# Kernel tuning notes

Measured on AMD Instinct MI355X. Metric: run time of the kernel, lower is better.

The kernel has to match this reference:

```python
"""Hybrid decoder trunk: DEPTH post-norm (DeepNorm) layers, each a single mixer sub-layer with
parallel head groups: forgetting attention (FoX), chunkwise retention (RetNet) and stick-breaking
attention, all reading the same residual-stream input through one combined input projection,
each branch gated by SiLU(gate), concatenated over head groups into one output projection.

Inputs:
  x           (BATCH, SEQ, D_MODEL)
  w_in        (DEPTH, D_MODEL, 4*D_MIX + N_FOX_HEADS)   columns: [q | k | v | gate | forget-gate logits]
  b_fgate     (DEPTH, N_FOX_HEADS)
  ret_gn_gain (DEPTH, D_RET)
  w_out       (DEPTH, D_MIX, D_MODEL)
  ln_gain     (DEPTH, D_MODEL)
  ln_bias     (DEPTH, D_MODEL)
Output: (BATCH, SEQ, D_MODEL)
"""
import jax, jax.numpy as jnp
from jax import lax

D_MODEL = 1024
BATCH = 16
SEQ = 2048
DEPTH = 2

HEAD_DIM = 64
N_FOX_HEADS = 6
N_RET_HEADS = 6
N_SB_HEADS = 4
N_HEADS = N_FOX_HEADS + N_RET_HEADS + N_SB_HEADS
D_MIX = N_HEADS * HEAD_DIM
D_RET = N_RET_HEADS * HEAD_DIM
Q_BLOCK = 128
RET_CHUNK = 128
ROPE_BASE = 10000.0
LN_EPS = 1e-5
GN_EPS = 1e-5
DEEPNORM_ALPHA = (2 * DEPTH) ** 0.25
DEEPNORM_BETA = (8 * DEPTH) ** -0.25
FGATE_BIAS_MEAN = 3.0


def _layernorm(x, gain, bias):
    xf = x.astype(jnp.float32)
    mu = jnp.mean(xf, axis=-1, keepdims=True)
    var = jnp.mean(jnp.square(xf - mu), axis=-1, keepdims=True)
    return ((xf - mu) * lax.rsqrt(var + LN_EPS) * gain + bias).astype(x.dtype)


def _rotary(t, pos):
    half = t.shape[-1] // 2
    inv_freq = 1.0 / (ROPE_BASE ** (jnp.arange(half, dtype=jnp.float32) / half))
    ang = pos[:, None] * inv_freq[None, :]
    cos, sin = jnp.cos(ang), jnp.sin(ang)
    t1, t2 = t[..., :half], t[..., half:]
    return jnp.concatenate([t1 * cos - t2 * sin, t1 * sin + t2 * cos], axis=-1)


def _to_blocks(t, n_blocks, block):
    B, H = t.shape[0], t.shape[1]
    t = t.reshape((B, H, n_blocks, block) + t.shape[3:])
    return jnp.moveaxis(t, 2, 0)


def _from_blocks(o):
    nb, B, H, blk, d = o.shape
    return o.transpose(1, 0, 3, 2, 4).reshape(B, nb * blk, H * d)


def _fox_attention(q, k, v, c):
    B, H, S, d = q.shape
    nb = S // Q_BLOCK
    scale = d ** -0.5
    k_pos = jnp.arange(S)

    def block(args):
        qi, ci, i = args
        q_pos = i * Q_BLOCK + jnp.arange(Q_BLOCK)
        s = jnp.einsum('bhqd,bhkd->bhqk', qi, k).astype(jnp.float32) * scale
        s = s + ci[..., None] - c[:, :, None, :]
        s = jnp.where(k_pos[None, :] <= q_pos[:, None], s, -jnp.inf)
        p = jax.nn.softmax(s, axis=-1)
        return jnp.einsum('bhqk,bhkd->bhqd', p.astype(v.dtype), v)

    o = lax.map(block, (_to_blocks(q, nb, Q_BLOCK), _to_blocks(c, nb, Q_BLOCK), jnp.arange(nb)))
    return _from_blocks(o)


def _stick_breaking(q, k, v):
    B, H, S, d = q.shape
    nb = S // Q_BLOCK
    scale = d ** -0.5
    k_pos = jnp.arange(S)

    def block(args):
        qi, i = args
        q_pos = i * Q_BLOCK + jnp.arange(Q_BLOCK)
        z = jnp.einsum('bhqd,bhkd->bhqk', qi, k).astype(jnp.float32) * scale
        strict = k_pos[None, :] < q_pos[:, None]
        log_rem = jnp.where(strict, jax.nn.log_sigmoid(-z), 0.0)
        tail = lax.cumsum(log_rem, axis=3, reverse=True) - log_rem
        log_a = jax.nn.log_sigmoid(z) + tail
        a = jnp.where(strict, jnp.exp(log_a), 0.0)
        return jnp.einsum('bhqk,bhkd->bhqd', a.astype(v.dtype), v)

    o = lax.map(block, (_to_blocks(q, nb, Q_BLOCK), jnp.arange(nb)))
    return _from_blocks(o)


def _retention(q, k, v, gn_gain):
    B, H, S, d = q.shape
    C = RET_CHUNK
    nc = S // C
    pos = jnp.arange(S, dtype=jnp.float32)
    q = _rotary(q, pos)
    k = _rotary(k, pos) * (d ** -0.5)
    log_g = jnp.log(1.0 - 2.0 ** (-5.0 - jnp.arange(H, dtype=jnp.float32)))
    idx = jnp.arange(C, dtype=jnp.float32)
    diff = idx[:, None] - idx[None, :]
    intra_decay = jnp.where(diff >= 0, jnp.exp(jnp.maximum(diff, 0.0)[None] * log_g[:, None, None]), 0.0)
    query_decay = jnp.exp((idx[None, :] + 1.0) * log_g[:, None])
    key_decay = jnp.exp((C - 1.0 - idx[None, :]) * log_g[:, None])
    chunk_decay = jnp.exp(C * log_g)

    def step(state, inp):
        qc, kc, vc = inp
        scores = jnp.einsum('bhnd,bhmd->bhnm', qc, kc) * intra_decay
        o = jnp.einsum('bhnm,bhmv->bhnv', scores, vc)
        o = o + jnp.einsum('bhnd,bhdv->bhnv', qc, state) * query_decay[:, :, None]
        new_state = chunk_decay[:, None, None] * state + jnp.einsum(
            'bhmd,bhmv->bhdv', kc * key_decay[:, :, None], vc)
        return new_state, o

    state0 = jnp.zeros((B, H, d, d), jnp.float32)
    _, o = lax.scan(step, state0, (_to_blocks(q, nc, C), _to_blocks(k, nc, C), _to_blocks(v, nc, C)))
    o = o.transpose(1, 0, 3, 2, 4)
    o = o.reshape(B, S, H, d)
    mu = jnp.mean(o, axis=-1, keepdims=True)
    var = jnp.mean(jnp.square(o - mu), axis=-1, keepdims=True)
    o = (o - mu) * lax.rsqrt(var + GN_EPS) * gn_gain.astype(jnp.float32).reshape(H, d)
    return o.reshape(B, S, H * d)


def _hybrid_layer(x, w_in, b_fgate, gn_gain, w_out, ln_gain, ln_bias):
    B, S, _ = x.shape
    proj = jnp.einsum('bsd,de->bse', x, w_in)
    q = proj[..., :D_MIX]
    k = proj[..., D_MIX:2 * D_MIX]
    v = proj[..., 2 * D_MIX:3 * D_MIX]
    gate = proj[..., 3 * D_MIX:4 * D_MIX]
    f_logit = (proj[..., 4 * D_MIX:] + b_fgate).astype(jnp.float32)

    def heads(t):
        return t.reshape(B, S, N_HEADS, HEAD_DIM).transpose(0, 2, 1, 3)

    q, k, v = heads(q), heads(k), heads(v)
    f0, f1 = 0, N_FOX_HEADS
    r0, r1 = N_FOX_HEADS, N_FOX_HEADS + N_RET_HEADS

    c = lax.cumsum(jax.nn.log_sigmoid(f_logit), axis=1).transpose(0, 2, 1)
    o_fox = _fox_attention(q[:, f0:f1], k[:, f0:f1], v[:, f0:f1], c)
    o_ret = _retention(q[:, r0:r1].astype(jnp.float32), k[:, r0:r1].astype(jnp.float32),
                       v[:, r0:r1].astype(jnp.float32), gn_gain).astype(x.dtype)
    o_sb = _stick_breaking(q[:, r1:], k[:, r1:], v[:, r1:])

    y = jnp.concatenate([o_fox.astype(x.dtype), o_ret, o_sb.astype(x.dtype)], axis=-1) * jax.nn.silu(gate)
    out = jnp.einsum('bse,ed->bsd', y, w_out)
    return _layernorm(DEEPNORM_ALPHA * x + out, ln_gain, ln_bias)


def setup_inputs(seed: int = 0) -> dict:
    key = jax.random.key(seed)
    ks = jax.random.split(key, 10)
    std_in = D_MODEL ** -0.5
    x = jax.random.normal(ks[0], (BATCH, SEQ, D_MODEL), jnp.float32)
    w_qk = jax.random.normal(ks[1], (DEPTH, D_MODEL, 2 * D_MIX), jnp.float32) * std_in
    w_v = jax.random.normal(ks[2], (DEPTH, D_MODEL, D_MIX), jnp.float32) * (std_in * DEEPNORM_BETA)
    w_g = jax.random.normal(ks[3], (DEPTH, D_MODEL, D_MIX), jnp.float32) * std_in
    w_f = jax.random.normal(ks[4], (DEPTH, D_MODEL, N_FOX_HEADS), jnp.float32) * std_in
    w_in = jnp.concatenate([w_qk, w_v, w_g, w_f], axis=-1)
    b_fgate = FGATE_BIAS_MEAN + jax.random.normal(ks[5], (DEPTH, N_FOX_HEADS), jnp.float32)
    ret_gn_gain = 1.0 + 0.02 * jax.random.normal(ks[6], (DEPTH, D_RET), jnp.float32)
    w_out = jax.random.normal(ks[7], (DEPTH, D_MIX, D_MODEL), jnp.float32) * (D_MIX ** -0.5 * DEEPNORM_BETA)
    ln_gain = 1.0 + 0.02 * jax.random.normal(ks[8], (DEPTH, D_MODEL), jnp.float32)
    ln_bias = 0.02 * jax.random.normal(ks[9], (DEPTH, D_MODEL), jnp.float32)
    return {'x': x, 'w_in': w_in, 'b_fgate': b_fgate, 'ret_gn_gain': ret_gn_gain,
            'w_out': w_out, 'ln_gain': ln_gain, 'ln_bias': ln_bias}


def reference(x, w_in, b_fgate, ret_gn_gain, w_out, ln_gain, ln_bias):
    for layer in range(DEPTH):
        x = _hybrid_layer(x, w_in[layer], b_fgate[layer], ret_gn_gain[layer],
                          w_out[layer], ln_gain[layer], ln_bias[layer])
    return x
```

## Files before the change

### kernel.hip

```cpp
#include <hip/hip_runtime.h>
#include <hip/hip_cooperative_groups.h>
#include <cstdio>
#include <cstdint>
#include <cmath>
namespace cg = cooperative_groups;
namespace pg8 {
#define PG8_LAS __attribute__((address_space(3)))
typedef unsigned short bf16_t;
typedef short bf16x8 __attribute__((ext_vector_type(8)));
typedef float f32x4 __attribute__((ext_vector_type(4)));
typedef unsigned u32x4 __attribute__((ext_vector_type(4)));
constexpr int BM = 256, BK = 64, HALF = 128, HTB = HALF * BK * 2  , STAGE_BYTES = 8 * HTB, NXCD = 8, WGM = 8;

__host__ __device__ __forceinline__ int lds_byte(int r, int c) { const int st = (r >> 4) * 2 + (c >> 5), rr = r & 15, cc = c & 31, ob = rr * 64 + cc * 2; return st * 1024 + (ob ^ (((ob >> 9) & 1) << 5)); }
__host__ __device__ __forceinline__ void stage_rc(int b, int& R, int& C) { const int st = b / 1024, sb = b % 1024, swz = sb ^ (((sb >> 9) & 1) << 5); R = (st >> 1) * 16 + swz / 64; C = (st & 1) * 32 + (swz % 64) / 2; }
__host__ __device__ __forceinline__ int perm32(int rho) { const int n = rho >> 4, i = rho & 15; return 8 * (i >> 2) + 4 * n + (i & 3); }

struct Unit { int pm, pn; };
struct Gemm { const bf16_t* A; const bf16_t* Bt; int M, N, K; };

struct StaticOrder {
    int nM, nN, nwg, G, c;
    __host__ __device__ void init(int M, int N, int G_, int c_) { nM = M / BM; nN = N / BM; nwg = nM * nN; G = G_; c = c_; }
    __host__ __device__ bool next(int i, Unit& u) const {
        const long L = (long)i * G + c; if (L >= nwg) return false;
        int wgid = (int)L; { const int q = nwg / NXCD, r = nwg % NXCD, xcd = wgid % NXCD, off = wgid / NXCD; wgid = (xcd < r ? xcd * (q + 1) : r * (q + 1) + (xcd - r) * q) + off; }
        const int nig = WGM * nN, gid = wgid / nig, fm = gid * WGM, gsz = (nM - fm) < WGM ? (nM - fm) : WGM;
        u.pm = fm + ((wgid % nig) % gsz); u.pn = (wgid % nig) / gsz; return true;
    }
    __device__ __forceinline__ void a_ready(const Unit&) const {}
    __device__ __forceinline__ void done(const Unit&) const {}
};

__device__ __forceinline__ unsigned cvt_pk_bf16(float lo, float hi) { unsigned r; asm volatile("v_cvt_pk_bf16_f32 %0, %1, %2" : "=v"(r) : "v"(lo), "v"(hi)); return r; }
typedef float f32x2 __attribute__((ext_vector_type(2)));
__device__ __forceinline__ f32x2 gelu_pk(f32x2 v) {
    const f32x2 av = __builtin_elementwise_abs(v), d = av * 0.2316418882f + 1.0f;
    f32x2 t; t.x = __builtin_amdgcn_rcpf(d.x); t.y = __builtin_amdgcn_rcpf(d.y);
    f32x2 q = t * 0.5307027145f + (-0.7265760135f); q = q * t + 0.7107068705f; q = q * t + (-0.142248368f); q = q * t + 0.127414796f; q = q * t;
    const f32x2 s = (v * v) * (-0.72134752044f);
    f32x2 e; e.x = __builtin_amdgcn_exp2f(s.x); e.y = __builtin_amdgcn_exp2f(s.y);
    const f32x2 m = v * (q * e), r = v - m;
    f32x2 o; o.x = v.x < 0.f ? m.x : r.x; o.y = v.y < 0.f ? m.y : r.y; return o;
}

template <int ACT  > struct EpiBf16 {
    static constexpr bool PERM = true, AFTER_DRAIN = false; static_assert(ACT == 0 || ACT == 1, "EpiBf16: ACT is 0 (none) or 1 (gelu_pk)");
    bf16_t* O; int ldc; const float* bias; int split_cols; size_t split_stride; float scale0;
    __device__ __forceinline__ void operator()(const f32x4 (&acc)[2][2][4][2], const Unit& u, int wr, int wc, int fr, int fq) const {
        const int row0 = u.pm * BM + wr * 64 + fr; int colt = u.pn * BM; bf16_t* base = O;
        float sc = 1.f; if (split_cols) { const int t = colt / split_cols; base += (size_t)t * split_stride; colt -= t * split_cols; if (t == 0) sc = scale0; }
        const int col0 = colt + wc * 32 + 8 * fq, bcol0 = u.pn * BM + wc * 32 + 8 * fq;
        f32x4 bv[2][2];
#pragma unroll
        for (int bj = 0; bj < 2; ++bj)
#pragma unroll
            for (int n = 0; n < 2; ++n) bv[bj][n] = bias ? *(const f32x4*)(bias + bcol0 + bj * HALF + 4 * n) : (f32x4){0.f, 0.f, 0.f, 0.f};
#pragma unroll
        for (int ai = 0; ai < 2; ++ai)
#pragma unroll
            for (int m = 0; m < 4; ++m) { bf16_t* rowp = base + (size_t)(row0 + ai * HALF + m * 16) * ldc + col0;
#pragma unroll
                for (int bj = 0; bj < 2; ++bj) { f32x4 v0 = acc[ai][bj][m][0] + bv[bj][0], v1 = acc[ai][bj][m][1] + bv[bj][1];
                    if (ACT == 1) { f32x2 a = gelu_pk((f32x2){v0[0], v0[1]}), b = gelu_pk((f32x2){v0[2], v0[3]}), c = gelu_pk((f32x2){v1[0], v1[1]}), d = gelu_pk((f32x2){v1[2], v1[3]});
                        v0 = (f32x4){a.x, a.y, b.x, b.y}; v1 = (f32x4){c.x, c.y, d.x, d.y}; }
                    v0 = v0 * sc; v1 = v1 * sc; u32x4 w; w.x = cvt_pk_bf16(v0[0], v0[1]); w.y = cvt_pk_bf16(v0[2], v0[3]); w.z = cvt_pk_bf16(v1[0], v1[1]); w.w = cvt_pk_bf16(v1[2], v1[3]);
                    *(u32x4*)(rowp + bj * HALF) = w; } }
    }
};
struct EpiResid {
    static constexpr bool PERM = true, AFTER_DRAIN = false;
    const float* res; float* out; int ldc; float alpha;
    __device__ __forceinline__ void operator()(const f32x4 (&acc)[2][2][4][2], const Unit& u, int wr, int wc, int fr, int fq) const {
        const int row0 = u.pm * BM + wr * 64 + fr; const int col0 = u.pn * BM + wc * 32 + 8 * fq;
#pragma unroll
        for (int ai = 0; ai < 2; ++ai)
#pragma unroll
            for (int m = 0; m < 4; ++m) { const size_t ro = (size_t)(row0 + ai * HALF + m * 16) * ldc + col0;
#pragma unroll
                for (int bj = 0; bj < 2; ++bj) {
                    const f32x4 r0 = *(const f32x4*)(res + ro + bj * HALF), r1 = *(const f32x4*)(res + ro + bj * HALF + 4);
                    const f32x4 v0 = acc[ai][bj][m][0] + r0 * alpha, v1 = acc[ai][bj][m][1] + r1 * alpha;
                    *(f32x4*)(out + ro + bj * HALF) = v0; *(f32x4*)(out + ro + bj * HALF + 4) = v1; } }
    }
};
struct EpiInProj {
    static constexpr bool PERM = true, AFTER_DRAIN = false;
    bf16_t* O; const float* rope;
    __device__ __forceinline__ void operator()(const f32x4 (&acc)[2][2][4][2], const Unit& u, int wr, int wc, int fr, int fq) const {
        const int row0 = u.pm * BM + wr * 64 + fr;
#pragma unroll
        for (int bj = 0; bj < 2; ++bj) {
            const int colg = u.pn * BM + bj * HALF + wc * 32, col0 = colg + 8 * fq, head = colg >> 6;
            const bool isrot = (head >= 6 && head < 12) || (head >= 22 && head < 28);
            const float sc = (head < 6 || (head >= 12 && head < 16)) ? 0.125f * 1.4426950408889634f : (head >= 16 ? 0.125f : 1.f);
            const bool issc = (head < 6 || (head >= 12 && head < 16));
            const int i0 = ((colg & 63) + 8 * fq) >> 1;
#pragma unroll
            for (int ai = 0; ai < 2; ++ai)
#pragma unroll
                for (int m = 0; m < 4; ++m) {
                    const int row = row0 + ai * HALF + m * 16;
                    f32x4 v0 = acc[ai][bj][m][0], v1 = acc[ai][bj][m][1];
                    if (isrot) {
                        const int pos = row & 2047;
                        const f32x4 c = *(const f32x4*)(rope + pos * 32 + i0), s = *(const f32x4*)(rope + 2048 * 32 + pos * 32 + i0);
                        f32x4 w0, w1;
                        w0[0] = (v0[0] * c[0] - v0[1] * s[0]) * sc; w0[1] = (v0[0] * s[0] + v0[1] * c[0]) * sc;
                        w0[2] = (v0[2] * c[1] - v0[3] * s[1]) * sc; w0[3] = (v0[2] * s[1] + v0[3] * c[1]) * sc;
                        w1[0] = (v1[0] * c[2] - v1[1] * s[2]) * sc; w1[1] = (v1[0] * s[2] + v1[1] * c[2]) * sc;
                        w1[2] = (v1[2] * c[3] - v1[3] * s[3]) * sc; w1[3] = (v1[2] * s[3] + v1[3] * c[3]) * sc;
                        v0 = w0; v1 = w1;
                    }
                    if (issc) { v0 = v0 * sc; v1 = v1 * sc; }
                    u32x4 w; w.x = cvt_pk_bf16(v0[0], v0[1]); w.y = cvt_pk_bf16(v0[2], v0[3]); w.z = cvt_pk_bf16(v1[0], v1[1]); w.w = cvt_pk_bf16(v1[2], v1[3]);
                    *(u32x4*)(O + ((size_t)((row >> 11) * 64 + head) * 2048 + (row & 2047)) * 64 + (col0 & 63)) = w;
                }
        }
    }
};
template <class Epi, class Sched, bool ALIGN_EPI = false, bool SP2 = false>
__device__ __forceinline__ void gemm_phase(PG8_LAS unsigned char* lds, const Gemm g, const Sched& S, const Epi& E) {
    int tid = threadIdx.x; asm volatile("" : "+v"(tid));
    const int wid = __builtin_amdgcn_readfirstlane(tid >> 6), lane = tid & 63, wr = wid >> 2, wc = wid & 3, fr = lane & 15, fq = lane >> 4;
    const int K = g.K, nt = K / BK;
    unsigned voffA[2], voffB[2];
#pragma unroll
    for (int i = 0; i < 2; ++i) { int R, C; stage_rc(tid * 16 + i * 8192, R, C); const int Rb = Epi::PERM ? ((R & ~31) + perm32(R & 31)) : R;
        voffA[i] = (unsigned)(R * K + C) * 2u; voffB[i] = (unsigned)(Rb * K + C) * 2u; }
    const size_t kstep = (size_t)(BK * 2);
    const size_t hstep = (size_t)HALF * K * 2;
    const size_t tstep = 2 * hstep;
    const unsigned ldsw = (unsigned)wid * 1024u;
    const int aoff = lds_byte(wr * 64 + fr, fq * 8), boff = lds_byte(wc * 32 + fr, fq * 8);
#define PG8_SA(b, h) (((b) * 2 + (h)) * HTB)
#define PG8_SB(b, h) ((4 + (b) * 2 + (h)) * HTB)
// ... 76 lines not shown
        if (!has_next) break;
#pragma unroll
        for (int a = 0; a < 2; ++a)
#pragma unroll
            for (int b = 0; b < 2; ++b)
#pragma unroll
                for (int m = 0; m < 4; ++m)
#pragma unroll
                    for (int n = 0; n < 2; ++n) acc[a][b][m][n] = (f32x4){0.f, 0.f, 0.f, 0.f};
        cur = nxt; cA = nA; cB = nB; ++ui;
        if constexpr (ALIGN_EPI) { if (wr == 1) PG8_BAR; }
    }
    PG8_WAIT_V(0);
    if constexpr (!ALIGN_EPI) { if (wr == 0) PG8_BAR; }
    PG8_BAR;
    if constexpr (Epi::AFTER_DRAIN) { E.fused(acc, cur, wr, wc, fr, fq, lds, wid, lane); S.done(cur); }
#undef PG8_SA
#undef PG8_SB
#undef PG8_STAGE
#undef PG8_LDA
#undef PG8_LDB
#undef PG8_MMA
#undef PG8_WAIT_V
#undef PG8_WAIT_L
#undef PG8_BAR
#undef PG8_SCHED
}
}

#ifndef MIX_MASK
#define MIX_MASK 7
#endif
#define NAIVE_MIX (MIX_MASK != 7)
constexpr int NB = 16, SEQ = 2048, DM = 1024, MTOK = NB * SEQ, NQ = 4096, DIN = 4102, NL = 2;
constexpr int HF = 6, HR = 6, HS = 4, HD = 64;
constexpr float LN_EPS = 1e-5f, GN_EPS = 1e-5f;
constexpr float DN_ALPHA = 1.4142135623730951f;
constexpr float LOG2E = 1.4426950408889634f;
typedef unsigned short bf16_t;
typedef float f32x4 __attribute__((ext_vector_type(4)));
typedef unsigned u32x4 __attribute__((ext_vector_type(4)));
typedef unsigned u32x2 __attribute__((ext_vector_type(2)));

constexpr size_t MiB = 1u << 20;
constexpr size_t WS_QKVG = 0;
constexpr size_t WS_Y    = 256 * MiB;
constexpr size_t WS_XB   = 320 * MiB;
constexpr size_t WS_WIN  = 384 * MiB;
constexpr size_t WS_WOUT = 400 * MiB;
constexpr size_t WS_FLOG = 404 * MiB;
constexpr size_t WS_C    = 405 * MiB;
constexpr size_t WS_ROPE = 406 * MiB;
constexpr size_t WS_CTR  = 407 * MiB;
constexpr size_t WS_END  = 408 * MiB;

constexpr int LDS_BYTES = 147456;

struct Params {
    const float *x, *w_in, *b_fgate, *gn_gain, *w_out, *ln_gain, *ln_bias;
    float* out; unsigned char* ws;
    int ph_lo, ph_hi;
};

__device__ __forceinline__ unsigned f2bf(float f) { unsigned u = __builtin_bit_cast(unsigned, f); return (u + 0x7fffu + ((u >> 16) & 1u)) >> 16; }
__device__ __forceinline__ unsigned pk2(float lo, float hi) { return f2bf(lo) | (f2bf(hi) << 16); }
__device__ __forceinline__ float bflo(unsigned u) { return __builtin_bit_cast(float, u << 16); }
__device__ __forceinline__ float bfhi(unsigned u) { return __builtin_bit_cast(float, u & 0xffff0000u); }
__device__ __forceinline__ float wave_sum(float v) {
#pragma unroll
    for (int o = 1; o < 64; o <<= 1) v += __shfl_xor(v, o);
    return v;
}
__device__ __forceinline__ float logsig_acc(float z) { return fminf(z, 0.f) - log1pf(expf(-fabsf(z))); }

__device__ __forceinline__ int rowmap_in(int n) {
    const bool r = (n >= 384 && n < 768) || (n >= 1408 && n < 1792); const int d = n & 63; return r ? (n & ~63) + ((d & 31) << 1) + (d >> 5) : n;
}
template <bool MAP> __device__ __forceinline__ void transpose_item(const float* W, int ldw, int K, bf16_t* WT, float* scr, int kb, int nb, int lane) {
    const int k0 = 64 * kb, n0 = 32 * nb;
#pragma unroll 8
    for (int i = 0; i < 32; ++i) { const int kk = 2 * i + (lane >> 5); scr[kk * 33 + (lane & 31)] = W[(size_t)(k0 + kk) * ldw + n0 + (lane & 31)]; }
    __builtin_amdgcn_wave_barrier(); asm volatile("s_waitcnt lgkmcnt(0)" ::: "memory");
    const int c = lane & 7;
#pragma unroll
    for (int j = 0; j < 4; ++j) { const int n = (lane >> 3) + 8 * j; const float* s = scr + (8 * c) * 33 + n;
        u32x4 o; o.x = pk2(s[0 * 33], s[1 * 33]); o.y = pk2(s[2 * 33], s[3 * 33]); o.z = pk2(s[4 * 33], s[5 * 33]); o.w = pk2(s[6 * 33], s[7 * 33]);
        const int nr = MAP ? rowmap_in(n0 + n) : (n0 + n); *(u32x4*)(WT + (size_t)nr * K + k0 + 8 * c) = o; }
    __builtin_amdgcn_wave_barrier(); asm volatile("s_waitcnt lgkmcnt(0)" ::: "memory");
}

__device__ __forceinline__ void stage_wf(const Params& P, int l, float* wfs) {
    for (int i = threadIdx.x; i < 6 * 1024; i += 512) { const int k = i / 6, h = i % 6; wfs[h * 1024 + k] = P.w_in[((size_t)l * DM + k) * DIN + NQ + h]; }
}
__device__ __forceinline__ void row_emit(const f32x4 (&v)[4], bf16_t* xbrow, const float* wfs, float* flogrow, int lane) {
#pragma unroll
    for (int j = 0; j < 4; ++j) { u32x2 o; o.x = pk2(v[j].x, v[j].y); o.y = pk2(v[j].z, v[j].w); ((u32x2*)xbrow)[lane + 64 * j] = o; }
    float a0 = 0.f, a1 = 0.f, a2 = 0.f, a3 = 0.f, a4 = 0.f, a5 = 0.f;
#pragma unroll
    for (int j = 0; j < 4; ++j) {
        const float* wp = wfs + 4 * lane + 256 * j;
        f32x4 w;
        w = *(const f32x4*)(wp);          a0 += v[j].x * w.x + v[j].y * w.y + v[j].z * w.z + v[j].w * w.w;
        w = *(const f32x4*)(wp + 1024);   a1 += v[j].x * w.x + v[j].y * w.y + v[j].z * w.z + v[j].w * w.w;
        w = *(const f32x4*)(wp + 2048);   a2 += v[j].x * w.x + v[j].y * w.y + v[j].z * w.z + v[j].w * w.w;
        w = *(const f32x4*)(wp + 3072);   a3 += v[j].x * w.x + v[j].y * w.y + v[j].z * w.z + v[j].w * w.w;
        w = *(const f32x4*)(wp + 4096);   a4 += v[j].x * w.x + v[j].y * w.y + v[j].z * w.z + v[j].w * w.w;
        w = *(const f32x4*)(wp + 5120);   a5 += v[j].x * w.x + v[j].y * w.y + v[j].z * w.z + v[j].w * w.w;
    }
    a0 = wave_sum(a0); a1 = wave_sum(a1); a2 = wave_sum(a2); a3 = wave_sum(a3); a4 = wave_sum(a4); a5 = wave_sum(a5);
    float r = a0; if (lane == 1) r = a1; if (lane == 2) r = a2; if (lane == 3) r = a3; if (lane == 4) r = a4; if (lane == 5) r = a5;
    if (lane < 6) flogrow[lane] = r;
}

__device__ __forceinline__ void phase0(const Params& P, unsigned char* lds) {
    int tid = threadIdx.x; asm volatile("" : "+v"(tid));
    const int lane = tid & 63, wave = tid >> 6;
    const int gw = blockIdx.x * 8 + wave, NGW = gridDim.x * 8;
    unsigned char* ws = P.ws;
    if (blockIdx.x == 0 && tid < 64) ((unsigned*)(ws + WS_CTR))[tid] = 0u;
    float* scr = (float*)lds + wave * (64 * 33);
    float* wfs = (float*)(lds + 8 * 64 * 33 * 4);
    stage_wf(P, 0, wfs);
    constexpr int I_IN = (DM / 64) * (NQ / 32), I_OUT = (DM / 64) * (DM / 32);
    for (int it = gw; it < NL * (I_IN + I_OUT); it += NGW) {
        int r = it; const int l = r / (I_IN + I_OUT); r -= l * (I_IN + I_OUT);
        if (r < I_IN) transpose_item<true>(P.w_in + (size_t)l * DM * DIN, DIN, DM, (bf16_t*)(ws + WS_WIN) + (size_t)l * NQ * DM, scr, r / (NQ / 32), r % (NQ / 32), lane);
        else { r -= I_IN; transpose_item<false>(P.w_out + (size_t)l * DM * DM, DM, DM, (bf16_t*)(ws + WS_WOUT) + (size_t)l * DM * DM, scr, r / (DM / 32), r % (DM / 32), lane); }
    }
    for (int i = blockIdx.x * 512 + tid; i < SEQ * 32; i += gridDim.x * 512) {
        const int pos = i >> 5, f = i & 31; const float invf = (float)(1.0 / exp2((double)f * (13.287712379549449 / 32.0))); const float ang = (float)pos * invf;
        const double t = (double)ang * 0.15915494309189535; const float fr = (float)(t - floor(t));
        ((float*)(ws + WS_ROPE))[i] = __builtin_amdgcn_cosf(fr); ((float*)(ws + WS_ROPE))[SEQ * 32 + i] = __builtin_amdgcn_sinf(fr);
    }
    __syncthreads();
    for (int m = gw; m < MTOK; m += NGW) {
        const f32x4* xr = (const f32x4*)(P.x + (size_t)m * DM) + lane; f32x4 v[4];
#pragma unroll
        for (int j = 0; j < 4; ++j) v[j] = xr[64 * j];
        row_emit(v, (bf16_t*)(ws + WS_XB) + (size_t)m * DM, wfs, (float*)(ws + WS_FLOG) + (size_t)m * 8, lane);
    }
    __syncthreads();
}

__device__ __forceinline__ void fgate_cumsum(const Params& P, int l) {
    int tid = threadIdx.x; asm volatile("" : "+v"(tid));
    const int lane = tid & 63, wave = tid >> 6;
    const int gw = blockIdx.x * 8 + wave;
    if (gw >= NB * HF) return;
    const int b = gw / HF, h = gw % HF; const float bias = P.b_fgate[l * HF + h];
    const float* fl = (const float*)(P.ws + WS_FLOG) + ((size_t)b * SEQ + lane * 32) * 8 + h;
    float vals[32]; float run = 0.f;
#pragma unroll
    for (int i = 0; i < 32; ++i) { run += logsig_acc(fl[i * 8] + bias); vals[i] = run; }
    float incl = run;
#pragma unroll
    for (int o = 1; o < 64; o <<= 1) { const float t = __shfl_up(incl, o); if (lane >= o) incl += t; }
    const float excl = incl - run;
    float* c = (float*)(P.ws + WS_C) + ((size_t)(b * HF + h)) * SEQ + lane * 32;
#pragma unroll
    for (int i = 0; i < 32; ++i) c[i] = vals[i] + excl;
}

typedef short bf16x8 __attribute__((ext_vector_type(8)));
typedef short s16x4 __attribute__((ext_vector_type(4)));
typedef float f32x16 __attribute__((ext_vector_type(16)));
typedef float f32x2_t __attribute__((ext_vector_type(2)));
typedef __bf16 bf16x2_t __attribute__((ext_vector_type(2)));
__device__ __forceinline__ unsigned cvtpk(float lo, float hi) { f32x2_t v = {lo, hi}; bf16x2_t b = __builtin_convertvector(v, bf16x2_t); return __builtin_bit_cast(unsigned, b); }
#define PACK8(P, B) __builtin_bit_cast(bf16x8, (u32x4){cvtpk(P[B], P[B + 1]), cvtpk(P[B + 2], P[B + 3]), cvtpk(P[B + 4], P[B + 5]), cvtpk(P[B + 6], P[B + 7])})
#define MFMA32(a, b, c) __builtin_amdgcn_mfma_f32_32x32x16_bf16((a), (b), (c), 0, 0, 0)
typedef short v4i16_t __attribute__((ext_vector_type(4)));
__device__ __forceinline__ s16x4 vtr(const bf16_t* p) { return __builtin_bit_cast(s16x4, __builtin_amdgcn_ds_read_tr16_b64_v4i16((__attribute__((address_space(3))) v4i16_t*)p)); }
__device__ __forceinline__ int crow(int r, int hi) { return (r & 3) + 8 * (r >> 2) + 4 * hi; }
constexpr int KP = 72, VP = 68, SP = 68;
constexpr int L_K = 0, L_V = L_K + 2 * 64 * KP * 2, L_C2 = L_V + 2 * 64 * KP * 2, L_WSF = L_C2 + SEQ * 4, L_STG = L_WSF + 8 * 64 * 4, L_FLG = L_STG + 8 * 32 * SP * 4, L_QW = L_FLG + 64, L_KT = L_QW + 16, L_ST = L_KT + 2 * 64 * KP * 2, L_MIX_END = L_ST + 64 * KP * 2;
static_assert(L_MIX_END <= LDS_BYTES, "mixer LDS map");
constexpr float C2S = 0.125f * 1.4426950408889634f;
#ifndef RS
#define RS 4
#endif
#define TILE_BARRIER() asm volatile("s_waitcnt lgkmcnt(0)\n\ts_barrier" ::: "memory")
constexpr float FOX_THR = 6.f;
constexpr float SB_CUT = -160.f;

template <int MODE> __device__ __forceinline__ void attn_unit(const Params& P, int l, int b, int hh, int qb_arg, unsigned char* lds) {
    int tid = threadIdx.x; asm volatile("" : "+v"(tid));
    const int lane = tid & 63, wave = __builtin_amdgcn_readfirstlane(tid >> 6), r32 = lane & 31, hi = lane >> 5;
    const bf16_t* base = (const bf16_t*)(P.ws + WS_QKVG) + ((size_t)(b * 64 + hh) * SEQ) * 64;
    constexpr size_t KOFF = (size_t)16 * SEQ * 64, VOFF = 2 * KOFF, GOFF = 3 * KOFF;
    bf16_t* Ks = (bf16_t*)(lds + L_K); bf16_t* Vt = (bf16_t*)(lds + L_V); float* c2s = (float*)(lds + L_C2);
    bf16_t* Ktt = (bf16_t*)(lds + L_KT); bf16_t* St = (bf16_t*)(lds + L_ST);
    float* wsf = (float*)(lds + L_WSF) + wave * 64; float* stg = (float*)(lds + L_STG) + wave * (32 * SP);
    const float lg2 = (MODE == 2) ? log2f(1.f - exp2f(-5.f - (float)(hh - HF))) : 0.f;
    f32x16 sacc;
#pragma unroll
    for (int r = 0; r < 16; ++r) sacc[r] = 0.f;
  for (int qb = (MODE == 2 ? 0 : qb_arg); qb <= (MODE == 2 ? 7 : qb_arg); ++qb) {
    const int q0 = qb * 256, qw0 = q0 + wave * 32, t = qw0 + r32;
    const int NT = (MODE == 2) ? 4 : 4 * (qb + 1);
    if (MODE == 2 && qb > 0) __syncthreads();
    float ct2 = 0.f;
    const float* cg_ = (const float*)(P.ws + WS_C) + (size_t)(b * HF + (MODE == 0 ? hh : 0)) * SEQ;
    if (MODE == 0) ct2 = cg_[t] * LOG2E;
    bf16x8 qf[4];
#pragma unroll
    for (int d0 = 0; d0 < 4; ++d0) qf[d0] = *(const bf16x8*)(base + (size_t)t * 64 + d0 * 16 + hi * 8);
    const int lk_key = tid >> 3, lk_ch = tid & 7, lv_key = tid & 63, lv_ch = tid >> 6;
    const bf16_t* kg = base + KOFF + (size_t)lk_key * 64 + lk_ch * 8;
    const bf16_t* vg = base + VOFF + (size_t)lk_key * 64 + lk_ch * 8;
    const int kt0 = (MODE != 2) ? NT - 1 : 4 * qb, kstep = (MODE != 2) ? -1 : 1;
    u32x4 kreg[RS], vreg[RS]; float creg[RS];
#pragma unroll
    for (int u = 0; u < RS; ++u) { creg[u] = 0.f; if (MODE == 0 && tid < 64) creg[u] = cg_[64 * (kt0 + u * kstep) + tid]; kreg[u] = *(const u32x4*)(kg + (size_t)(kt0 + u * kstep) * 64 * 64); vreg[u] = *(const u32x4*)(vg + (size_t)(kt0 + u * kstep) * 64 * 64); }
// ... 191 lines not shown
        const u32x2 gt = gts[i];
        const float g0 = bflo(gt.x), g1 = bfhi(gt.x), g2 = bflo(gt.y), g3 = bfhi(gt.y);
        u32x2 w; w.x = cvtpk(ov[0] * g0 / (1.f + __expf(-g0)), ov[1] * g1 / (1.f + __expf(-g1))); w.y = cvtpk(ov[2] * g2 / (1.f + __expf(-g2)), ov[3] * g3 / (1.f + __expf(-g3)));
        *(u32x2*)(Y + (size_t)row * DM + ch * 4) = w;
    }
    if (MODE == 2 && wave < 4 && qb < 7) {
        bf16_t* sp = St + (32 * (wave >> 1) + r32) * KP + 32 * (wave & 1) + 4 * hi;
#pragma unroll
        for (int g = 0; g < 4; ++g) { u32x2 w; w.x = cvtpk(sacc[4 * g], sacc[4 * g + 1]); w.y = cvtpk(sacc[4 * g + 2], sacc[4 * g + 3]); *(u32x2*)(sp + 8 * g) = w; }
    }
  }
}

__device__ __forceinline__ void mixer_phase(const Params& P, int l, unsigned char* lds, int slot, int tmask = 7) {
    unsigned* ctr = (unsigned*)(P.ws + WS_CTR) + 16 * slot;
    volatile int* qw = (volatile int*)(lds + L_QW);
    int nxt = 0;
    if (threadIdx.x == 0) nxt = (int)atomicAdd(ctr, 1u);
    for (;;) {
        __syncthreads();
        if (threadIdx.x == 0) qw[0] = nxt;
        __syncthreads();
        const int u = qw[0];
        if (u >= 96 + 8 * 160) break;
        if (threadIdx.x == 0) nxt = (int)atomicAdd(ctr, 1u);
        if (u < 96) { if (tmask & 2) attn_unit<2>(P, l, u / 6, HF + u % 6, 0, lds); }
        else { const int v = u - 96, qb = 7 - v / 160, idx = v % 160;
            if (idx < 96) { if (tmask & 1) attn_unit<0>(P, l, idx / 6, idx % 6, qb, lds); }
            else { if (tmask & 4) attn_unit<1>(P, l, (idx - 96) / 4, HF + HR + (idx - 96) % 4, qb, lds); } }
    }
    __syncthreads();
}

__device__ __forceinline__ void phase4(const Params& P, int l, unsigned char* lds) {
    int tid = threadIdx.x; asm volatile("" : "+v"(tid));
    const int lane = tid & 63, wave = tid >> 6;
    const int gw = blockIdx.x * 8 + wave, NGW = gridDim.x * 8;
    float* wfs = (float*)lds;
    if (l + 1 < NL) { stage_wf(P, l + 1, wfs); }
    __syncthreads();
    const float* gp = P.ln_gain + l * DM; const float* bp = P.ln_bias + l * DM;
    f32x4 g[4], bb[4];
#pragma unroll
    for (int j = 0; j < 4; ++j) { g[j] = ((const f32x4*)gp)[lane + 64 * j]; bb[j] = ((const f32x4*)bp)[lane + 64 * j]; }
    for (int m = gw; m < MTOK; m += NGW) {
        f32x4* xr = (f32x4*)(P.out + (size_t)m * DM) + lane; f32x4 v[4]; float s = 0.f;
#pragma unroll
        for (int j = 0; j < 4; ++j) { v[j] = xr[64 * j]; s += (v[j].x + v[j].y) + (v[j].z + v[j].w); }
        const float mean = wave_sum(s) * (1.f / DM); float s2 = 0.f;
#pragma unroll
        for (int j = 0; j < 4; ++j) { v[j] = v[j] - mean; s2 += (v[j].x * v[j].x + v[j].y * v[j].y) + (v[j].z * v[j].z + v[j].w * v[j].w); }
        const float rstd = rsqrtf(wave_sum(s2) * (1.f / DM) + LN_EPS);
#pragma unroll
        for (int j = 0; j < 4; ++j) { v[j] = v[j] * rstd * g[j] + bb[j]; xr[64 * j] = v[j]; }
        if (l + 1 < NL) row_emit(v, (bf16_t*)(P.ws + WS_XB) + (size_t)m * DM, wfs, (float*)(P.ws + WS_FLOG) + (size_t)m * 8, lane);
    }
    __syncthreads();
}

#define LAS __attribute__((address_space(3)))
#define XB_TMO      128
#define XB_XCNT(j)  (256  + 64 * (j))
#define XB_XSUB(j)  (1280 + 64 * (j))
#define XB_XGEN(j)  (2304 + 64 * (j))
#define XB_TOP      3328
#define XB_TOPGEN   3392
#define XCD_BAR_WORDS 3456
#define XB_SPIN_CAP (1u << 18)

__device__ __forceinline__ unsigned xb_ld(unsigned* p)              { return __hip_atomic_load(p, __ATOMIC_RELAXED, __HIP_MEMORY_SCOPE_AGENT); }
__device__ __forceinline__ unsigned xb_add(unsigned* p, unsigned v) { return __hip_atomic_fetch_add(p, v, __ATOMIC_RELAXED, __HIP_MEMORY_SCOPE_AGENT); }
__device__ __forceinline__ unsigned xb_xcc_id() { return (unsigned)__builtin_amdgcn_s_getreg((3 << 11) | 20) & 0xFu; }
#define XB_SPIN(cond, bar) do { unsigned _sp = 0; while (cond) { __builtin_amdgcn_s_sleep(1); \
    if ((++_sp & 255u) == 0u) { if (xb_ld(&(bar)[XB_TMO])) break; if (_sp > XB_SPIN_CAP) { atomicAdd(&(bar)[XB_TMO], 1u); break; } } } } while (0)

struct XcdBarrier {
    unsigned* bar; unsigned x;
    volatile LAS unsigned* st;
};

__device__ __forceinline__ XcdBarrier xcd_barrier_post(unsigned* bar, volatile LAS unsigned* st) {
    XcdBarrier b; b.bar = bar; b.x = xb_xcc_id(); b.st = st;
    if (threadIdx.x == 0) (void)xb_add(&bar[XB_XCNT(b.x)], 1u);
    return b;
}
__device__ __forceinline__ void xcd_barrier_complete(unsigned* bar, unsigned x, unsigned& nloc, unsigned& nx) {
    const unsigned G = gridDim.x * gridDim.y * gridDim.z;
    unsigned sum, cnt, mine, sp = 0u;
    for (;;) {
        sum = 0u; cnt = 0u; mine = 0u;
#pragma unroll
        for (unsigned j = 0; j < 16; ++j) { const unsigned c = xb_ld(&bar[XB_XCNT(j)]); sum += c; cnt += (c > 0u) ? 1u : 0u; mine = (j == x) ? c : mine; }
        if (sum == G) break;
        __builtin_amdgcn_s_sleep(1);
        if ((++sp & 255u) == 0u) { if (xb_ld(&bar[XB_TMO])) break; if (sp > XB_SPIN_CAP) { atomicAdd(&bar[XB_TMO], 1u); break; } }
    }
    nloc = mine > 0u ? mine : 1u; nx = cnt > 0u ? cnt : 1u;
}

__device__ __forceinline__ void xcd_barrier(const XcdBarrier& b) {
    asm volatile("s_waitcnt vmcnt(0)" ::: "memory");
    __syncthreads();
    if (threadIdx.x == 0) {
        unsigned* bar = b.bar;
        __builtin_amdgcn_s_waitcnt(0);
        unsigned nloc = b.st[0], nx = b.st[1];
        if (nloc == 0u) { xcd_barrier_complete(bar, b.x, nloc, nx); b.st[0] = nloc; b.st[1] = nx; }
        const unsigned old = xb_add(&bar[XB_XSUB(b.x)], 1u);
        const unsigned gen = old / nloc;
        if (old + 1u == (gen + 1u) * nloc) {
            __builtin_amdgcn_fence(__ATOMIC_RELEASE, "agent");
            asm volatile("s_waitcnt vmcnt(0)" ::: "memory");
            const unsigned og = xb_add(&bar[XB_TOP], 1u);
            const unsigned tg = og / nx;
            if (og + 1u == (tg + 1u) * nx) xb_add(&bar[XB_TOPGEN], 1u);
            else XB_SPIN(xb_ld(&bar[XB_TOPGEN]) == tg, bar);
            __builtin_amdgcn_fence(__ATOMIC_ACQUIRE, "agent");
            xb_add(&bar[XB_XGEN(b.x)], 1u);
            asm volatile("s_waitcnt vmcnt(0)" ::: "memory");
        } else {
            XB_SPIN(xb_ld(&bar[XB_XGEN(b.x)]) == gen, bar);
            __builtin_amdgcn_fence(__ATOMIC_ACQUIRE, "agent");
            asm volatile("s_waitcnt vmcnt(0)" ::: "memory");
        }
    }
    __syncthreads();
}


__global__ void __launch_bounds__(512) hybrid_fwd(Params P) {
    extern __shared__ __attribute__((aligned(16))) unsigned char lds[];
    cg::grid_group grid = cg::this_grid();
    unsigned char* ws = P.ws;
    const int lo = P.ph_lo, hi = P.ph_hi;
#define RUN(k) (lo <= (k) && (k) < hi)
    unsigned* gbar = (unsigned*)(ws + WS_CTR) + 4096;
    volatile LAS unsigned* bst = (volatile LAS unsigned*)((LAS unsigned char*)lds + (LDS_BYTES - 16));
    if (threadIdx.x < 2) bst[threadIdx.x] = 0u;
    if (blockIdx.x == 0) for (int i = threadIdx.x; i < XCD_BAR_WORDS; i += 512) gbar[i] = 0u;
    __syncthreads();
    XcdBarrier xb; xb.bar = gbar; xb.x = 0; xb.st = bst;
#define SEAM(k) do { if (RUN(k) && RUN((k) + 1)) { if ((k) == 0) { grid.sync(); xb = xcd_barrier_post(gbar, bst); } else xcd_barrier(xb); } } while (0)
    if (RUN(0)) phase0(P, lds);
    SEAM(0);
#pragma unroll
    for (int l = 0; l < NL; ++l) {
        if (RUN(1 + 4 * l)) {
          fgate_cumsum(P, l);
          pg8::Gemm g{(const bf16_t*)(ws + WS_XB), (const bf16_t*)(ws + WS_WIN) + (size_t)l * NQ * DM, MTOK, NQ, DM};
          pg8::StaticOrder S; S.init(MTOK, NQ, (int)gridDim.x, (int)blockIdx.x);
          pg8::EpiInProj E{(bf16_t*)(ws + WS_QKVG), (const float*)(ws + WS_ROPE)};
          pg8::gemm_phase<pg8::EpiInProj, pg8::StaticOrder, true, true>((PG8_LAS unsigned char*)lds, g, S, E);
#ifdef PROBE_GEMM2
          xcd_barrier(xb); pg8::gemm_phase<pg8::EpiInProj, pg8::StaticOrder, true, true>((PG8_LAS unsigned char*)lds, g, S, E);
#endif
        }
        SEAM(1 + 4 * l);
        if (RUN(2 + 4 * l)) { mixer_phase(P, l, lds, l);
#ifdef PROBE_MIX2
            xcd_barrier(xb); mixer_phase(P, l, lds, 2 + l, PROBE_MIX2);
#endif
        }
        SEAM(2 + 4 * l);
        if (RUN(3 + 4 * l)) {
          pg8::Gemm g{(const bf16_t*)(ws + WS_Y), (const bf16_t*)(ws + WS_WOUT) + (size_t)l * DM * DM, MTOK, DM, DM};
          pg8::StaticOrder S; S.init(MTOK, DM, (int)gridDim.x, (int)blockIdx.x);
          pg8::EpiResid E{l == 0 ? P.x : P.out, P.out, DM, DN_ALPHA};
          pg8::gemm_phase<pg8::EpiResid, pg8::StaticOrder, true, true>((PG8_LAS unsigned char*)lds, g, S, E); }
        SEAM(3 + 4 * l);
        if (RUN(4 + 4 * l)) phase4(P, l, lds);
        SEAM(4 + 4 * l);
    }
#ifdef PROBE_SYNC
    for (int i = 0; i < 20; ++i) xcd_barrier(xb);
#endif
#undef RUN
#undef SEAM
}

extern "C" void kernel_launch(void* const* d_in, const int* in_sizes, int n_in, void* d_out, int out_size, void* d_ws, size_t ws_size, hipStream_t stream) {
    static int grid_blocks = 0;
    if (grid_blocks == 0) {
        if (n_in != 7 || out_size != MTOK * DM || ws_size < WS_END) { fprintf(stderr, "kernel_launch: unexpected shapes (n_in %d out %d ws %zu)\n", n_in, out_size, ws_size); grid_blocks = -1; return; }
        int dev = 0, cus = 0, per_cu = 0;
        (void)hipGetDevice(&dev);
        (void)hipDeviceGetAttribute(&cus, hipDeviceAttributeMultiprocessorCount, dev);
        if (hipFuncSetAttribute((const void*)hybrid_fwd, hipFuncAttributeMaxDynamicSharedMemorySize, LDS_BYTES) != hipSuccess) { fprintf(stderr, "kernel_launch: hipFuncSetAttribute failed\n"); grid_blocks = -1; return; }
        if (hipOccupancyMaxActiveBlocksPerMultiprocessor(&per_cu, (const void*)hybrid_fwd, 512, LDS_BYTES) != hipSuccess || per_cu < 1) { fprintf(stderr, "kernel_launch: occupancy query failed (%d)\n", per_cu); per_cu = 1; (void)hipGetLastError(); }
        grid_blocks = cus * per_cu;
    }
    if (grid_blocks < 0) return;
    Params p{};
    p.x = (const float*)d_in[0]; p.w_in = (const float*)d_in[1]; p.b_fgate = (const float*)d_in[2]; p.gn_gain = (const float*)d_in[3];
    p.w_out = (const float*)d_in[4]; p.ln_gain = (const float*)d_in[5]; p.ln_bias = (const float*)d_in[6];
    p.out = (float*)d_out; p.ws = (unsigned char*)d_ws;
    p.ph_lo = 0; p.ph_hi = 9;
    void* args[] = {&p};
    hipError_t e = hipLaunchCooperativeKernel((const void*)hybrid_fwd, dim3(grid_blocks), dim3(512), args, LDS_BYTES, stream);
    if (e != hipSuccess) fprintf(stderr, "cooperative launch failed: %s (grid %d)\n", hipGetErrorString(e), grid_blocks);
}
```

Measured before the change: 1.416 ms.

## Fuse layernorm into residual epilogue, parallelize forget-gate cumsum, drop initial grid sync

The intermediate layer's normalized output is no longer written back to the fp32 output. Per-row mean and rstd are stored instead, and the next out-projection epilogue reapplies the layernorm while reading the residual. The logsigmoid of the forget gate, including its bias, moves into row_emit. The cumulative sum now runs one block per (batch, head) with a block-wide scan instead of one wave per pair. Barrier counters are zeroed by a host memset, so the initial grid.sync can be removed. This saves a full fp32 store pass and a grid-wide sync, at the cost of an extra memset launch and recomputing the normalization in the epilogue.

Measured after the change: 1.390 ms. About the same (-1.8%).

```diff
diff --git a/kernel.hip b/kernel.hip
--- a/kernel.hip
+++ b/kernel.hip
@@ -70,18 +70,23 @@
 };
 struct EpiResid {
     static constexpr bool PERM = true, AFTER_DRAIN = false;
-    const float* res; float* out; int ldc; float alpha;
+    const float* res; float* out; int ldc; float alpha; const float* stats; const float* gain; const float* lnb;
     __device__ __forceinline__ void operator()(const f32x4 (&acc)[2][2][4][2], const Unit& u, int wr, int wc, int fr, int fq) const {
         const int row0 = u.pm * BM + wr * 64 + fr; const int col0 = u.pn * BM + wc * 32 + 8 * fq;
-#pragma unroll
-        for (int ai = 0; ai < 2; ++ai)
-#pragma unroll
-            for (int m = 0; m < 4; ++m) { const size_t ro = (size_t)(row0 + ai * HALF + m * 16) * ldc + col0;
-#pragma unroll
-                for (int bj = 0; bj < 2; ++bj) {
-                    const f32x4 r0 = *(const f32x4*)(res + ro + bj * HALF), r1 = *(const f32x4*)(res + ro + bj * HALF + 4);
+        const bool ln = stats != nullptr;
+#pragma unroll
+        for (int bj = 0; bj < 2; ++bj) {
+            f32x4 g0 = {1.f, 1.f, 1.f, 1.f}, g1 = g0, b0 = {0.f, 0.f, 0.f, 0.f}, b1 = b0;
+            if (ln) { g0 = *(const f32x4*)(gain + col0 + bj * HALF); g1 = *(const f32x4*)(gain + col0 + bj * HALF + 4); b0 = *(const f32x4*)(lnb + col0 + bj * HALF); b1 = *(const f32x4*)(lnb + col0 + bj * HALF + 4); }
+#pragma unroll
+            for (int ai = 0; ai < 2; ++ai)
+#pragma unroll
+                for (int m = 0; m < 4; ++m) { const int row = row0 + ai * HALF + m * 16; const size_t ro = (size_t)row * ldc + col0 + bj * HALF;
+                    f32x4 r0 = *(const f32x4*)(res + ro), r1 = *(const f32x4*)(res + ro + 4);
+                    if (ln) { const float mean = stats[2 * row], rstd = stats[2 * row + 1]; r0 = (r0 - mean) * rstd * g0 + b0; r1 = (r1 - mean) * rstd * g1 + b1; }
                     const f32x4 v0 = acc[ai][bj][m][0] + r0 * alpha, v1 = acc[ai][bj][m][1] + r1 * alpha;
-                    *(f32x4*)(out + ro + bj * HALF) = v0; *(f32x4*)(out + ro + bj * HALF + 4) = v1; } }
+                    *(f32x4*)(out + ro) = v0; *(f32x4*)(out + ro + 4) = v1; }
+        }
     }
 };
 struct EpiInProj {
@@ -264,7 +269,8 @@
 constexpr size_t WS_C    = 405 * MiB;
 constexpr size_t WS_ROPE = 406 * MiB;
 constexpr size_t WS_CTR  = 407 * MiB;
-constexpr size_t WS_END  = 408 * MiB;
+constexpr size_t WS_STATS = 408 * MiB;
+constexpr size_t WS_END  = 409 * MiB;
 
 constexpr int LDS_BYTES = 147456;
 
@@ -304,7 +310,7 @@
 __device__ __forceinline__ void stage_wf(const Params& P, int l, float* wfs) {
     for (int i = threadIdx.x; i < 6 * 1024; i += 512) { const int k = i / 6, h = i % 6; wfs[h * 1024 + k] = P.w_in[((size_t)l * DM + k) * DIN + NQ + h]; }
 }
-__device__ __forceinline__ void row_emit(const f32x4 (&v)[4], bf16_t* xbrow, const float* wfs, float* flogrow, int lane) {
+__device__ __forceinline__ void row_emit(const f32x4 (&v)[4], bf16_t* xbrow, const float* wfs, float* flogrow, const float* bias6, int lane) {
 #pragma unroll
     for (int j = 0; j < 4; ++j) { u32x2 o; o.x = pk2(v[j].x, v[j].y); o.y = pk2(v[j].z, v[j].w); ((u32x2*)xbrow)[lane + 64 * j] = o; }
     float a0 = 0.f, a1 = 0.f, a2 = 0.f, a3 = 0.f, a4 = 0.f, a5 = 0.f;
@@ -321,7 +327,7 @@
     }
     a0 = wave_sum(a0); a1 = wave_sum(a1); a2 = wave_sum(a2); a3 = wave_sum(a3); a4 = wave_sum(a4); a5 = wave_sum(a5);
     float r = a0; if (lane == 1) r = a1; if (lane == 2) r = a2; if (lane == 3) r = a3; if (lane == 4) r = a4; if (lane == 5) r = a5;
-    if (lane < 6) flogrow[lane] = r;
+    if (lane < 6) flogrow[lane] = logsig_acc(r + bias6[lane]);
 }
 
 __device__ __forceinline__ void phase0(const Params& P, unsigned char* lds) {
@@ -329,7 +335,6 @@
     const int lane = tid & 63, wave = tid >> 6;
     const int gw = blockIdx.x * 8 + wave, NGW = gridDim.x * 8;
     unsigned char* ws = P.ws;
-    if (blockIdx.x == 0 && tid < 64) ((unsigned*)(ws + WS_CTR))[tid] = 0u;
     float* scr = (float*)lds + wave * (64 * 33);
     float* wfs = (float*)(lds + 8 * 64 * 33 * 4);
     stage_wf(P, 0, wfs);
@@ -349,28 +354,29 @@
         const f32x4* xr = (const f32x4*)(P.x + (size_t)m * DM) + lane; f32x4 v[4];
 #pragma unroll
         for (int j = 0; j < 4; ++j) v[j] = xr[64 * j];
-        row_emit(v, (bf16_t*)(ws + WS_XB) + (size_t)m * DM, wfs, (float*)(ws + WS_FLOG) + (size_t)m * 8, lane);
-    }
-    __syncthreads();
-}
-
-__device__ __forceinline__ void fgate_cumsum(const Params& P, int l) {
+        row_emit(v, (bf16_t*)(ws + WS_XB) + (size_t)m * DM, wfs, (float*)(ws + WS_FLOG) + (size_t)m * 8, P.b_fgate, lane);
+    }
+    __syncthreads();
+}
+
+__device__ __forceinline__ void fgate_cumsum(const Params& P, int l, unsigned char* lds) {
+    if (blockIdx.x >= NB * HF) return;
     int tid = threadIdx.x; asm volatile("" : "+v"(tid));
     const int lane = tid & 63, wave = tid >> 6;
-    const int gw = blockIdx.x * 8 + wave;
-    if (gw >= NB * HF) return;
-    const int b = gw / HF, h = gw % HF; const float bias = P.b_fgate[l * HF + h];
-    const float* fl = (const float*)(P.ws + WS_FLOG) + ((size_t)b * SEQ + lane * 32) * 8 + h;
-    float vals[32]; float run = 0.f;
-#pragma unroll
-    for (int i = 0; i < 32; ++i) { run += logsig_acc(fl[i * 8] + bias); vals[i] = run; }
-    float incl = run;
+    const int b = blockIdx.x / HF, h = blockIdx.x % HF;
+    const float* fl = (const float*)(P.ws + WS_FLOG) + ((size_t)b * SEQ + 4 * tid) * 8 + h;
+    float v0 = fl[0], v1 = v0 + fl[8], v2 = v1 + fl[16], v3 = v2 + fl[24];
+    float incl = v3;
 #pragma unroll
     for (int o = 1; o < 64; o <<= 1) { const float t = __shfl_up(incl, o); if (lane >= o) incl += t; }
-    const float excl = incl - run;
-    float* c = (float*)(P.ws + WS_C) + ((size_t)(b * HF + h)) * SEQ + lane * 32;
-#pragma unroll
-    for (int i = 0; i < 32; ++i) c[i] = vals[i] + excl;
+    float* tot = (float*)lds;
+    if (lane == 63) tot[wave] = incl;
+    __syncthreads();
+    float base = incl - v3;
+#pragma unroll
+    for (int w = 0; w < 7; ++w) if (w < wave) base += tot[w];
+    *(f32x4*)((float*)(P.ws + WS_C) + (size_t)(b * HF + h) * SEQ + 4 * tid) = (f32x4){v0 + base, v1 + base, v2 + base, v3 + base};
+    __syncthreads();
 }
 
 typedef short bf16x8 __attribute__((ext_vector_type(8)));
@@ -668,8 +674,9 @@
         for (int j = 0; j < 4; ++j) { v[j] = v[j] - mean; s2 += (v[j].x * v[j].x + v[j].y * v[j].y) + (v[j].z * v[j].z + v[j].w * v[j].w); }
         const float rstd = rsqrtf(wave_sum(s2) * (1.f / DM) + LN_EPS);
 #pragma unroll
-        for (int j = 0; j < 4; ++j) { v[j] = v[j] * rstd * g[j] + bb[j]; xr[64 * j] = v[j]; }
-        if (l + 1 < NL) row_emit(v, (bf16_t*)(P.ws + WS_XB) + (size_t)m * DM, wfs, (float*)(P.ws + WS_FLOG) + (size_t)m * 8, lane);
+        for (int j = 0; j < 4; ++j) { v[j] = v[j] * rstd * g[j] + bb[j]; if (l + 1 == NL) xr[64 * j] = v[j]; }
+        if (l + 1 < NL) { row_emit(v, (bf16_t*)(P.ws + WS_XB) + (size_t)m * DM, wfs, (float*)(P.ws + WS_FLOG) + (size_t)m * 8, P.b_fgate + (l + 1) * HF, lane);
+            if (lane == 0) { ((float*)(P.ws + WS_STATS))[2 * m] = mean; ((float*)(P.ws + WS_STATS))[2 * m + 1] = rstd; } }
     }
     __syncthreads();
 }
@@ -753,16 +760,16 @@
     unsigned* gbar = (unsigned*)(ws + WS_CTR) + 4096;
     volatile LAS unsigned* bst = (volatile LAS unsigned*)((LAS unsigned char*)lds + (LDS_BYTES - 16));
     if (threadIdx.x < 2) bst[threadIdx.x] = 0u;
-    if (blockIdx.x == 0) for (int i = threadIdx.x; i < XCD_BAR_WORDS; i += 512) gbar[i] = 0u;
-    __syncthreads();
-    XcdBarrier xb; xb.bar = gbar; xb.x = 0; xb.st = bst;
-#define SEAM(k) do { if (RUN(k) && RUN((k) + 1)) { if ((k) == 0) { grid.sync(); xb = xcd_barrier_post(gbar, bst); } else xcd_barrier(xb); } } while (0)
+    __syncthreads();
+    XcdBarrier xb = xcd_barrier_post(gbar, bst);
+    if (hi < 0) grid.sync();
+#define SEAM(k) do { if (RUN(k) && RUN((k) + 1)) xcd_barrier(xb); } while (0)
     if (RUN(0)) phase0(P, lds);
     SEAM(0);
 #pragma unroll
     for (int l = 0; l < NL; ++l) {
         if (RUN(1 + 4 * l)) {
-          fgate_cumsum(P, l);
+          fgate_cumsum(P, l, lds);
           pg8::Gemm g{(const bf16_t*)(ws + WS_XB), (const bf16_t*)(ws + WS_WIN) + (size_t)l * NQ * DM, MTOK, NQ, DM};
           pg8::StaticOrder S; S.init(MTOK, NQ, (int)gridDim.x, (int)blockIdx.x);
           pg8::EpiInProj E{(bf16_t*)(ws + WS_QKVG), (const float*)(ws + WS_ROPE)};
@@ -781,7 +788,7 @@
         if (RUN(3 + 4 * l)) {
           pg8::Gemm g{(const bf16_t*)(ws + WS_Y), (const bf16_t*)(ws + WS_WOUT) + (size_t)l * DM * DM, MTOK, DM, DM};
           pg8::StaticOrder S; S.init(MTOK, DM, (int)gridDim.x, (int)blockIdx.x);
-          pg8::EpiResid E{l == 0 ? P.x : P.out, P.out, DM, DN_ALPHA};
+          pg8::EpiResid E{l == 0 ? P.x : P.out, P.out, DM, DN_ALPHA, l == 0 ? (const float*)nullptr : (const float*)(ws + WS_STATS), P.ln_gain + (l - 1) * DM, P.ln_bias + (l - 1) * DM};
           pg8::gemm_phase<pg8::EpiResid, pg8::StaticOrder, true, true>((PG8_LAS unsigned char*)lds, g, S, E); }
         SEAM(3 + 4 * l);
         if (RUN(4 + 4 * l)) phase4(P, l, lds);
@@ -811,6 +818,7 @@
     p.w_out = (const float*)d_in[4]; p.ln_gain = (const float*)d_in[5]; p.ln_bias = (const float*)d_in[6];
     p.out = (float*)d_out; p.ws = (unsigned char*)d_ws;
     p.ph_lo = 0; p.ph_hi = 9;
+    if (hipMemsetAsync((char*)d_ws + WS_CTR, 0, 65536, stream) != hipSuccess) { fprintf(stderr, "kernel_launch: hipMemsetAsync failed\n"); return; }
     void* args[] = {&p};
     hipError_t e = hipLaunchCooperativeKernel((const void*)hybrid_fwd, dim3(grid_blocks), dim3(512), args, LDS_BYTES, stream);
     if (e != hipSuccess) fprintf(stderr, "cooperative launch failed: %s (grid %d)\n", hipGetErrorString(e), grid_blocks);
```
